# Kernel tuning notes

Hardware: AMD Instinct MI355X
Metric: run time of the kernel (lower is better)

## Reference

```python
"""Hybrid YOCO-style decoder trunk: RWKV-7 time-mixing layers (self-decoder half) followed by
MoBA block-sparse attention layers (cross-decoder half) that all read ONE shared K/V produced
from the residual stream after the last RWKV-7 layer (including its FFN). Every sub-layer is a
pre-RMSNorm, adaLN-modulated (shift/scale/gate from a per-sequence conditioning vector c)
residual branch. Channel mixer: dense SwiGLU. Softmax attention is NoPE with per-head QK RMS-norm.

Inputs:  x (BATCH, SEQ, D_MODEL) float32, c (BATCH, D_MODEL) float32, plus parameters.
Output:  (BATCH, SEQ, D_MODEL).
"""
import jax, jax.numpy as jnp
from jax import lax

D_MODEL = 1024
BATCH = 4
SEQ = 8192
DEPTH = 2

N_A_LAYERS = max(1, DEPTH // 2)
N_B_LAYERS = DEPTH - N_A_LAYERS
HEAD_DIM = 64
N_HEADS_A = D_MODEL // HEAD_DIM
N_HEADS_B = D_MODEL // HEAD_DIM
DECAY_LORA = 64
AAA_LORA = 64
GATE_LORA = 160
N_SHIFT_MIX = 6
FFN_HIDDEN = -(-8 * D_MODEL // (3 * 256)) * 256
MOBA_BLOCK = 256
MOBA_TOPK = 3
Q_CHUNK = 16
NORM_EPS = 1e-6
GN_EPS = 64e-5
L2_EPS = 1e-12


def rms_norm(x, g):
    xf = x.astype(jnp.float32)
    y = xf * lax.rsqrt(jnp.mean(xf * xf, axis=-1, keepdims=True) + NORM_EPS)
    return (y * g.astype(jnp.float32)).astype(x.dtype)


def ada_params(c, w, b, n):
    m = jax.nn.silu(c) @ w + b
    return jnp.split(m[:, None, :], n, axis=-1)


def swiglu(h, w_gate, w_up, w_down):
    return (jax.nn.silu(h @ w_gate) * (h @ w_up)) @ w_down


def _rwkv7_step(S, inp):
    r, w, k, v, a, b = inp
    sa = jnp.einsum('bhij,bhj->bhi', S, a)
    S = S * w[:, :, None, :] + sa[..., None] * b[:, :, None, :] + v[..., None] * k[:, :, None, :]
    y = jnp.einsum('bhij,bhj->bhi', S, r)
    return S, y


def rwkv7_time_mix(h, mu, w_rkv, w0, w1, w2, a0, a1, a2, g1, g2, k_k, k_a, r_k, lnx_g, lnx_b, w_o):
    B, T, D = h.shape
    H, N = N_HEADS_A, HEAD_DIM
    heads = lambda z: z.reshape(B, T, H, N)
    h_prev = jnp.pad(h, ((0, 0), (1, 0), (0, 0)))[:, :-1]
    xs = h[None] + (h_prev - h)[None] * mu[:, None, None, :]
    r, k, v = jnp.einsum('sbtd,sde->sbte', xs[:3], w_rkv)
    xw, xa, xg = xs[3], xs[4], xs[5]
    w = -jax.nn.softplus(-(w0 + jnp.tanh(xw @ w1) @ w2)) - 0.5
    a = jax.nn.sigmoid(a0 + (xa @ a1) @ a2)
    g = jax.nn.sigmoid(xg @ g1) @ g2
    kk = heads(k * k_k).astype(jnp.float32)
    kk = kk / jnp.maximum(jnp.sqrt(jnp.sum(kk * kk, axis=-1, keepdims=True)), L2_EPS)
    k = k * (1 + (a - 1) * k_a)
    decay = jnp.exp(-jnp.exp(w.astype(jnp.float32)))
    tm = lambda z: heads(z).astype(jnp.float32).transpose(1, 0, 2, 3)
    kk_t = kk.transpose(1, 0, 2, 3)
    seqs = (tm(r), tm(decay), tm(k), tm(v), -kk_t, kk_t * tm(a))
    S0 = jnp.zeros((B, H, N, N), jnp.float32)
    _, y = lax.scan(_rwkv7_step, S0, seqs)
    y = y.transpose(1, 0, 2, 3)
    mean = jnp.mean(y, axis=-1, keepdims=True)
    var = jnp.mean(jnp.square(y - mean), axis=-1, keepdims=True)
    yn = ((y - mean) * lax.rsqrt(var + GN_EPS)).reshape(B, T, D)
    yn = (yn * lnx_g.astype(jnp.float32) + lnx_b.astype(jnp.float32)).astype(h.dtype)
    bonus = jnp.sum(heads(r) * heads(k) * r_k, axis=-1, keepdims=True) * heads(v)
    return ((yn + bonus.reshape(B, T, D)) * g) @ w_o


def shared_kv(x, c, kv_norm_g, kv_w_ada, kv_b_ada, kv_w_k, kv_w_v, k_norm_g):
    B, T, D = x.shape
    H, HD = N_HEADS_B, HEAD_DIM
    shift, scale = ada_params(c, kv_w_ada, kv_b_ada, 2)
    h = rms_norm(x, kv_norm_g) * (1 + scale) + shift
    k = rms_norm((h @ kv_w_k).reshape(B, T, H, HD), k_norm_g)
    v = (h @ kv_w_v).reshape(B, T, H, HD)
    nb = -(-T // MOBA_BLOCK)
    pad = nb * MOBA_BLOCK - T
    to_blocks = lambda z: jnp.pad(z, ((0, 0), (0, pad), (0, 0), (0, 0))).reshape(
        B, nb, MOBA_BLOCK, H, HD).transpose(0, 3, 1, 2, 4)
    kb, vb = to_blocks(k), to_blocks(v)
    kmean = jnp.mean(kb.astype(jnp.float32), axis=3).astype(kb.dtype)
    return kb, vb, kmean


def moba_attention(h, w_q, q_norm_g, kb, vb, kmean, w_o):
    B, T, D = h.shape
    H, HD = N_HEADS_B, HEAD_DIM
    nb = kb.shape[2]
    topk = min(MOBA_TOPK, nb)
    nc = T // Q_CHUNK
    sm_scale = HEAD_DIM ** -0.5
    q = rms_norm((h @ w_q).reshape(B, T, H, HD), q_norm_g)
    q_chunks = q.reshape(B, nc, Q_CHUNK, H, HD).transpose(1, 0, 3, 2, 4)
    bi = jnp.arange(B)[:, None, None, None]
    hi = jnp.arange(H)[None, :, None, None]
    slot = jnp.arange(topk)
    blocks = jnp.arange(nb)
    key_off = jnp.arange(MOBA_BLOCK)
    q_off = jnp.arange(Q_CHUNK)

    def chunk(args):
        qc, ci = args
        t0 = ci * Q_CHUNK
        blk = t0 // MOBA_BLOCK
        gate = jnp.einsum('bhqd,bhnd->bhqn', qc, kmean).astype(jnp.float32)
        gate = jnp.where(blocks < blk, gate, -jnp.inf)
        _, idx = lax.top_k(gate, topk)
        k_sel = kb[bi, hi, idx]
        v_sel = vb[bi, hi, idx]
        s_sel = jnp.einsum('bhqd,bhqskd->bhqsk', qc, k_sel).astype(jnp.float32) * sm_scale
        s_sel = jnp.where((slot < blk)[:, None], s_sel, -jnp.inf)
        k_own = lax.dynamic_index_in_dim(kb, blk, axis=2, keepdims=False)
        v_own = lax.dynamic_index_in_dim(vb, blk, axis=2, keepdims=False)
        s_own = jnp.einsum('bhqd,bhkd->bhqk', qc, k_own).astype(jnp.float32) * sm_scale
        causal = (blk * MOBA_BLOCK + key_off)[None, :] <= (t0 + q_off)[:, None]
        s_own = jnp.where(causal, s_own, -jnp.inf)
        s = jnp.concatenate([s_sel.reshape(B, H, Q_CHUNK, topk * MOBA_BLOCK), s_own], axis=-1)
        p = jax.nn.softmax(s, axis=-1).astype(vb.dtype)
        p_sel = p[..., :topk * MOBA_BLOCK].reshape(B, H, Q_CHUNK, topk, MOBA_BLOCK)
        p_own = p[..., topk * MOBA_BLOCK:]
        return (jnp.einsum('bhqsk,bhqskd->bhqd', p_sel, v_sel)
                + jnp.einsum('bhqk,bhkd->bhqd', p_own, v_own))

    o = lax.map(chunk, (q_chunks, jnp.arange(nc)))
    o = o.transpose(1, 0, 3, 2, 4).reshape(B, T, D)
    return o @ w_o


def setup_inputs(seed: int = 0) -> dict:
    key = jax.random.key(seed)
    ks = iter(jax.random.split(key, 40))
    f32 = jnp.float32
    D, F, NA, NBL, HD = D_MODEL, FFN_HIDDEN, N_A_LAYERS, N_B_LAYERS, HEAD_DIM
    nrm = lambda shape, s: jax.random.normal(next(ks), shape, f32) * s
    uni = lambda shape, lo, hi: jax.random.uniform(next(ks), shape, f32, lo, hi)
    return {
        "x": nrm((BATCH, SEQ, D), 1.0),
        "c": nrm((BATCH, D), 1.0),
        "norm_g": 1.0 + nrm((DEPTH, 2, D), 0.1),
        "w_ada": nrm((DEPTH, 2, D, 3 * D), 0.5 * D ** -0.5),
        "b_ada": nrm((DEPTH, 2, 3 * D), 0.02),
        "rw_mu": uni((NA, N_SHIFT_MIX, D), 0.0, 1.0),
        "rw_w_rkv": nrm((NA, 3, D, D), D ** -0.5),
        "rw_w0": uni((NA, D), -6.0, 0.0),
        "rw_w1": nrm((NA, D, DECAY_LORA), D ** -0.5),
        "rw_w2": nrm((NA, DECAY_LORA, D), 0.5 * DECAY_LORA ** -0.5),
        "rw_a0": nrm((NA, D), 0.5),
        "rw_a1": nrm((NA, D, AAA_LORA), D ** -0.5),
        "rw_a2": nrm((NA, AAA_LORA, D), AAA_LORA ** -0.5),
        "rw_g1": nrm((NA, D, GATE_LORA), D ** -0.5),
        "rw_g2": nrm((NA, GATE_LORA, D), GATE_LORA ** -0.5),
        "rw_k_k": 0.85 + nrm((NA, D), 0.1),
        "rw_k_a": 1.0 + nrm((NA, D), 0.1),
        "rw_r_k": nrm((NA, N_HEADS_A, HD), 0.1),
        "rw_lnx_g": 1.0 + nrm((NA, D), 0.1),
        "rw_lnx_b": nrm((NA, D), 0.02),
        "rw_w_o": nrm((NA, D, D), D ** -0.5),
        "ffn_w_gate": nrm((DEPTH, D, F), D ** -0.5),
        "ffn_w_up": nrm((DEPTH, D, F), D ** -0.5),
        "ffn_w_down": nrm((DEPTH, F, D), F ** -0.5),
        "kv_norm_g": 1.0 + nrm((D,), 0.1),
        "kv_w_ada": nrm((D, 2 * D), 0.5 * D ** -0.5),
        "kv_b_ada": nrm((2 * D,), 0.02),
        "kv_w_k": nrm((D, D), D ** -0.5),
        "kv_w_v": nrm((D, D), D ** -0.5),
        "k_norm_g": 1.0 + nrm((HD,), 0.1),
        "mb_w_q": nrm((NBL, D, D), D ** -0.5),
        "mb_q_norm_g": 1.0 + nrm((NBL, HD), 0.1),
        "mb_w_o": nrm((NBL, D, D), D ** -0.5),
    }


def reference(x, c, norm_g, w_ada, b_ada, rw_mu, rw_w_rkv, rw_w0, rw_w1, rw_w2, rw_a0, rw_a1, rw_a2,
              rw_g1, rw_g2, rw_k_k, rw_k_a, rw_r_k, rw_lnx_g, rw_lnx_b, rw_w_o,
              ffn_w_gate, ffn_w_up, ffn_w_down, kv_norm_g, kv_w_ada, kv_b_ada, kv_w_k, kv_w_v,
              k_norm_g, mb_w_q, mb_q_norm_g, mb_w_o):
    kb = vb = kmean = None
    for i in range(DEPTH):
        shift, scale, gate = ada_params(c, w_ada[i, 0], b_ada[i, 0], 3)
        h = rms_norm(x, norm_g[i, 0]) * (1 + scale) + shift
        if i < N_A_LAYERS:
            j = i
            mix = rwkv7_time_mix(h, rw_mu[j], rw_w_rkv[j], rw_w0[j], rw_w1[j], rw_w2[j],
                                 rw_a0[j], rw_a1[j], rw_a2[j], rw_g1[j], rw_g2[j],
                                 rw_k_k[j], rw_k_a[j], rw_r_k[j], rw_lnx_g[j], rw_lnx_b[j], rw_w_o[j])
        else:
            j = i - N_A_LAYERS
            mix = moba_attention(h, mb_w_q[j], mb_q_norm_g[j], kb, vb, kmean, mb_w_o[j])
        x = x + gate * mix
        shift, scale, gate = ada_params(c, w_ada[i, 1], b_ada[i, 1], 3)
        h = rms_norm(x, norm_g[i, 1]) * (1 + scale) + shift
        x = x + gate * swiglu(h, ffn_w_gate[i], ffn_w_up[i], ffn_w_down[i])
        if i == N_A_LAYERS - 1:
            kb, vb, kmean = shared_kv(x, c, kv_norm_g, kv_w_ada, kv_b_ada, kv_w_k, kv_w_v, k_norm_g)
    return x
```

## Files before the change

kernel.hip:

```cpp
#include <hip/hip_runtime.h>
#include <hip/hip_cooperative_groups.h>
#include <cstdio>
namespace cg = cooperative_groups;

typedef unsigned short u16;
typedef __attribute__((ext_vector_type(8))) short bf16x8;
typedef __attribute__((ext_vector_type(4))) float f32x4;

#ifndef SINGLE_LAUNCH
#define SINGLE_LAUNCH 1
#endif

constexpr int NT = 512;
constexpr int NWV = 8;
constexpr int DM = 1024, NB = 4, TT = 8192, MT = NB * TT, FF = 2816, NH = 16;
constexpr int MODLD = 14336;
constexpr size_t MiB = 1u << 20;
constexpr size_t M1 = 1048576;

constexpr size_t WT_RKV = 0;
constexpr size_t WT_W1 = WT_RKV + 3 * M1;
constexpr size_t WT_A1 = WT_W1 + 256 * 1024;
constexpr size_t WT_G1 = WT_A1 + 256 * 1024;
constexpr size_t WT_W2 = WT_G1 + 256 * 1024;
constexpr size_t WT_A2 = WT_W2 + 256 * 1024;
constexpr size_t WT_G2 = WT_A2 + 256 * 1024;
constexpr size_t WT_WO = WT_G2 + 256 * 1024;
constexpr size_t WT_GU = WT_WO + M1;
constexpr size_t WT_DN = WT_GU + 2 * 5632 * 1024;
constexpr size_t WT_KVK = WT_DN + 2 * 1024 * 2816;
constexpr size_t WT_KVV = WT_KVK + M1;
constexpr size_t WT_Q = WT_KVV + M1;
constexpr size_t WT_MBO = WT_Q + M1;
constexpr size_t WT_END = WT_MBO + M1;
static_assert(WT_END * 2 <= 52 * MiB, "wt region");
constexpr size_t OFF_MOD = 52 * MiB;
constexpr size_t OFF_CNT = OFF_MOD + 4 * MODLD * 4;
constexpr size_t OFF_KMEAN = OFF_CNT + 2048 * 4;
constexpr size_t OFF_LSE = 53 * MiB;
constexpr size_t OFF_SLOT0 = 64 * MiB;
#define SLOT(i) (OFF_SLOT0 + (size_t)(i) * 64 * MiB)
#define DSLOT(p, i) ((unsigned char*)(p).out + (size_t)(i) * 64 * MiB)

constexpr int STG_LD = 132;
constexpr int STG_BYTES = 128 * STG_LD * 4;
constexpr int SMEM_BYTES = 2 * STG_BYTES + 256;

struct Params {
  const float* in[33];
  float* out;
  unsigned char* ws;
};

typedef __bf16 bf2v __attribute__((ext_vector_type(2)));
typedef float f2v __attribute__((ext_vector_type(2)));
__device__ __forceinline__ unsigned pack2(float a, float b) {
  f2v f = {a, b};
  bf2v r = __builtin_convertvector(f, bf2v);
  return __builtin_bit_cast(unsigned, r);
}
__device__ __forceinline__ u16 f2bf(float f) { return (u16)(pack2(f, 0.f) & 0xffffu); }
__device__ __forceinline__ float bf2f(u16 h) { return __uint_as_float(((unsigned)h) << 16); }
__device__ __forceinline__ float bflo(unsigned x) { return __uint_as_float(x << 16); }
__device__ __forceinline__ float bfhi(unsigned x) { return __uint_as_float(x & 0xffff0000u); }
__device__ __forceinline__ float frcp_(float x) { return __builtin_amdgcn_rcpf(x); }
__device__ __forceinline__ float sigmoidf_(float x) { return frcp_(1.f + __expf(-x)); }
__device__ __forceinline__ float siluf_(float x) { return x * frcp_(1.f + __expf(-x)); }
__device__ __forceinline__ float tanhf_(float x) { return 1.f - 2.f * frcp_(1.f + __expf(2.f * x)); }

template <int CTRL>
__device__ __forceinline__ float dppf(float x) {
  return __int_as_float(__builtin_amdgcn_update_dpp(0, __float_as_int(x), CTRL, 0xF, 0xF, true));
}
__device__ __forceinline__ float allreduce16(float x) {
  x += dppf<0xB1>(x);
  x += dppf<0x4E>(x);
  x += dppf<0x124>(x);
  x += dppf<0x128>(x);
  return x;
}
__device__ __forceinline__ float wave_sum(float x) {
#pragma unroll
  for (int o = 32; o >= 1; o >>= 1) x += __shfl_xor(x, o);
  return x;
}

__device__ __forceinline__ void unpack8(uint4 u, float* f) {
  f[0] = bflo(u.x); f[1] = bfhi(u.x); f[2] = bflo(u.y); f[3] = bfhi(u.y);
  f[4] = bflo(u.z); f[5] = bfhi(u.z); f[6] = bflo(u.w); f[7] = bfhi(u.w);
}
__device__ __forceinline__ uint4 pack8(const float* f) {
  uint4 o; o.x = pack2(f[0], f[1]); o.y = pack2(f[2], f[3]); o.z = pack2(f[4], f[5]); o.w = pack2(f[6], f[7]); return o;
}

struct TJob { const float* src; u16* dst; int K, N, Kp, Np, mode, which; };

__device__ __forceinline__ TJob get_job(const Params& p, int j) {
  u16* wt = (u16*)p.ws;
  TJob t;
// ... 83 lines not shown
        *(uint4*)(t.dst + (size_t)drow * t.Kp + k0 + kk0) = pack8(f);
      }
      __syncthreads();
      t = tn; n0 = n0n; k0 = k0n; it = itn;
    }
  }
  for (; it < total + NADA; it += gridDim.x) {
    {
      const int a = it - total;
      const int ncol0 = a * 64;
      const float* W; const float* bias; int ldw, nl0;
      if (ncol0 < 12288) {
        int g = ncol0 / 3072;
        W = p.in[3] + (size_t)g * 1024 * 3072; bias = p.in[4] + g * 3072; ldw = 3072; nl0 = ncol0 - g * 3072;
      } else {
        W = p.in[25]; bias = p.in[26]; ldw = 2048; nl0 = ncol0 - 12288;
      }
      float* sc = (float*)smem;
      float* red = (float*)(smem + 16384);
      const float* c = p.in[1];
      for (int i = tid; i < 4096; i += NT) sc[i] = siluf_(c[i]);
      __syncthreads();
      const int w = tid >> 6, lane = tid & 63;
      float a0 = 0, a1 = 0, a2 = 0, a3 = 0;
      const float* wp = W + (size_t)(w * 128) * ldw + nl0 + lane;
#pragma unroll 8
      for (int k = 0; k < 128; ++k) {
        float wv = wp[(size_t)k * ldw];
        int kk = w * 128 + k;
        a0 += sc[kk] * wv; a1 += sc[1024 + kk] * wv; a2 += sc[2048 + kk] * wv; a3 += sc[3072 + kk] * wv;
      }
      red[(w * 4 + 0) * 64 + lane] = a0; red[(w * 4 + 1) * 64 + lane] = a1;
      red[(w * 4 + 2) * 64 + lane] = a2; red[(w * 4 + 3) * 64 + lane] = a3;
      __syncthreads();
      if (tid < 256) {
        int b = tid >> 6;
        float s = 0.f;
#pragma unroll
        for (int ww = 0; ww < 8; ++ww) s += red[(ww * 4 + b) * 64 + lane];
        float* mod = (float*)(p.ws + OFF_MOD);
        mod[b * MODLD + ncol0 + lane] = s + bias[nl0 + lane];
      }
      __syncthreads();
    }
  }
}

__device__ __forceinline__ void phase_norm(const float* __restrict__ x, const float* __restrict__ g1, const float* __restrict__ mod,
                           int sh1, int sc1, u16* __restrict__ o1,
                           const float* __restrict__ g2, int sh2, int sc2, u16* __restrict__ o2) {
  const int lane = threadIdx.x & 63;
  const int gw = blockIdx.x * NWV + (threadIdx.x >> 6);
  const int nw = gridDim.x * NWV;
  auto ldrow = [&](int row, float4* v) {
    const float* xp = x + (size_t)row * DM;
#pragma unroll
    for (int ch = 0; ch < 2; ++ch) {
      const int col = (lane + 64 * ch) * 8;
      v[2 * ch] = *(const float4*)(xp + col); v[2 * ch + 1] = *(const float4*)(xp + col + 4);
    }
  };
  auto emit = [&](const float* xv, float rs, const float* gp, const float* shp, const float* scp, u16* op) {
    float4 g0 = *(const float4*)gp, g1_ = *(const float4*)(gp + 4);
    float4 s0 = *(const float4*)shp, s1 = *(const float4*)(shp + 4);
    float4 c0 = *(const float4*)scp, c1 = *(const float4*)(scp + 4);
    const float gg[8] = {g0.x, g0.y, g0.z, g0.w, g1_.x, g1_.y, g1_.z, g1_.w};
    const float sh[8] = {s0.x, s0.y, s0.z, s0.w, s1.x, s1.y, s1.z, s1.w};
    const float sc[8] = {c0.x, c0.y, c0.z, c0.w, c1.x, c1.y, c1.z, c1.w};
    float o[8];
#pragma unroll
    for (int e = 0; e < 8; ++e) o[e] = xv[e] * rs * gg[e] * (1.f + sc[e]) + sh[e];
    *(uint4*)op = pack8(o);
  };
  float4 v[4];
  int row = gw;
  if (row < MT) ldrow(row, v);
  for (; row < MT; row += nw) {
    float4 vn[4];
    const int rn = row + nw;
    ldrow(rn < MT ? rn : row, vn);
    __builtin_amdgcn_sched_barrier(0);
    float ss = 0.f;
#pragma unroll
    for (int i = 0; i < 4; ++i) ss += v[i].x * v[i].x + v[i].y * v[i].y + v[i].z * v[i].z + v[i].w * v[i].w;
    ss = wave_sum(ss);
    const float rs = rsqrtf(ss * (1.f / DM) + 1e-6f);
    const float* mb = mod + (size_t)(row >> 13) * MODLD;
#pragma unroll
    for (int ch = 0; ch < 2; ++ch) {
      const int col = (lane + 64 * ch) * 8;
      const float xv[8] = {v[2 * ch].x, v[2 * ch].y, v[2 * ch].z, v[2 * ch].w, v[2 * ch + 1].x, v[2 * ch + 1].y, v[2 * ch + 1].z, v[2 * ch + 1].w};
      emit(xv, rs, g1 + col, mb + sh1 + col, mb + sc1 + col, o1 + (size_t)row * DM + col);
      if (o2) emit(xv, rs, g2 + col, mb + sh2 + col, mb + sc2 + col, o2 + (size_t)row * DM + col);
    }
#pragma unroll
    for (int i = 0; i < 4; ++i) v[i] = vn[i];
  }
}

__device__ __forceinline__ void phase_norm_xs(const Params& p) {
  const float* x = p.in[0];
  const float* g1 = p.in[2];
  const float* mod = (const float*)(p.ws + OFF_MOD);
  const float* mu = p.in[5];
  const int lane = threadIdx.x & 63;
  const int gw = blockIdx.x * NWV + (threadIdx.x >> 6);
  const int nw = gridDim.x * NWV;
  float muv[6][2][8];
#pragma unroll
  for (int ch = 0; ch < 2; ++ch) {
    const int col = (lane + 64 * ch) * 8;
#pragma unroll
    for (int s6 = 0; s6 < 6; ++s6) {
      float4 m0 = *(const float4*)(mu + s6 * DM + col), m1 = *(const float4*)(mu + s6 * DM + col + 4);
      muv[s6][ch][0] = m0.x; muv[s6][ch][1] = m0.y; muv[s6][ch][2] = m0.z; muv[s6][ch][3] = m0.w;
      muv[s6][ch][4] = m1.x; muv[s6][ch][5] = m1.y; muv[s6][ch][6] = m1.z; muv[s6][ch][7] = m1.w;
    }
  }
  auto ldrow = [&](int row, float4* v, float4* u) {
    const bool first = (row & (TT - 1)) == 0;
    const float* xp = x + (size_t)row * DM;
    const float* xq = x + (size_t)(first ? row : row - 1) * DM;
#pragma unroll
    for (int ch = 0; ch < 2; ++ch) {
      const int col = (lane + 64 * ch) * 8;
      v[2 * ch] = *(const float4*)(xp + col); v[2 * ch + 1] = *(const float4*)(xp + col + 4);
      u[2 * ch] = *(const float4*)(xq + col); u[2 * ch + 1] = *(const float4*)(xq + col + 4);
    }
  };
  float4 v[4], u[4];
  int row = gw;
  if (row < MT) ldrow(row, v, u);
  for (; row < MT; row += nw) {
    float4 vn[4], un[4];
    const int rn = row + nw;
    ldrow(rn < MT ? rn : row, vn, un);
    __builtin_amdgcn_sched_barrier(0);
    const bool first = (row & (TT - 1)) == 0;
    float ss = 0.f, st = 0.f;
#pragma unroll
    for (int i = 0; i < 4; ++i) {
      ss += v[i].x * v[i].x + v[i].y * v[i].y + v[i].z * v[i].z + v[i].w * v[i].w;
      st += u[i].x * u[i].x + u[i].y * u[i].y + u[i].z * u[i].z + u[i].w * u[i].w;
    }
    ss = wave_sum(ss); st = wave_sum(st);
    const float rs = rsqrtf(ss * (1.f / DM) + 1e-6f);
    const float rt = first ? 0.f : rsqrtf(st * (1.f / DM) + 1e-6f);
    const float* mb = mod + (size_t)(row >> 13) * MODLD;
#pragma unroll
    for (int ch = 0; ch < 2; ++ch) {
      const int col = (lane + 64 * ch) * 8;
      float4 sh0 = *(const float4*)(mb + col), sh1 = *(const float4*)(mb + col + 4);
      float4 sc0 = *(const float4*)(mb + 1024 + col), sc1 = *(const float4*)(mb + 1024 + col + 4);
      float4 gm0 = *(const float4*)(g1 + col), gm1 = *(const float4*)(g1 + col + 4);
      const float gmv[8] = {gm0.x, gm0.y, gm0.z, gm0.w, gm1.x, gm1.y, gm1.z, gm1.w};
      const float sh[8] = {sh0.x, sh0.y, sh0.z, sh0.w, sh1.x, sh1.y, sh1.z, sh1.w};
      const float sc[8] = {sc0.x, sc0.y, sc0.z, sc0.w, sc1.x, sc1.y, sc1.z, sc1.w};
      const float xv[8] = {v[2 * ch].x, v[2 * ch].y, v[2 * ch].z, v[2 * ch].w, v[2 * ch + 1].x, v[2 * ch + 1].y, v[2 * ch + 1].z, v[2 * ch + 1].w};
      const float uv[8] = {u[2 * ch].x, u[2 * ch].y, u[2 * ch].z, u[2 * ch].w, u[2 * ch + 1].x, u[2 * ch + 1].y, u[2 * ch + 1].z, u[2 * ch + 1].w};
      float h[8], d[8];
#pragma unroll
      for (int e = 0; e < 8; ++e) {
        const float gg = gmv[e] * (1.f + sc[e]);
        h[e] = xv[e] * rs * gg + sh[e];
        const float q = first ? 0.f : (uv[e] * rt * gg + sh[e]);
        d[e] = q - h[e];
      }
#pragma unroll
      for (int s6 = 0; s6 < 6; ++s6) {
        float o[8];
#pragma unroll
        for (int e = 0; e < 8; ++e) o[e] = h[e] + d[e] * muv[s6][ch][e];
        *(uint4*)((u16*)(p.ws + SLOT(s6)) + (size_t)row * DM + col) = pack8(o);
      }
    }
#pragma unroll
    for (int i = 0; i < 4; ++i) { v[i] = vn[i]; u[i] = un[i]; }
  }
}

enum { EPI_BF16 = 0, EPI_TANH, EPI_SIG, EPI_DECAY, EPI_AK, EPI_RESID, EPI_SWIGLU, EPI_HEADNORM, EPI_VT };
struct Epi {
  u16* o16; float* o32; const float* res; const float* gate; int ldo;
  const float* v0; const float* v1; const float* v2;
  u16* kbuf; u16* kkbuf; u16* abbuf;
};

constexpr int G_BK = 64, G_HALF = 128, G_HT = G_HALF * G_BK;

__device__ __forceinline__ int lds_byte(int r, int c) {
  int st = (r >> 4) * 2 + (c >> 5), rr = r & 15, cc = c & 31, ob = rr * 64 + cc * 2;
  return st * 1024 + (ob ^ (((ob >> 9) & 1) << 5));
}
__device__ __forceinline__ void stage_rc(int b, int& R, int& C) {
  int st = b / 1024, sb = b % 1024, swz = sb ^ (((sb >> 9) & 1) << 5);
  R = (st >> 1) * 16 + swz / 64; C = (st & 1) * 32 + (swz % 64) / 2;
}

#define IS(x) ((((EPISET) >> (x)) & 1) && epi == (x))
template <int EPISET>
__device__ __forceinline__ void gemm_tile(const u16* __restrict__ A, const u16* __restrict__ Bt, const int K,
                                          const int brow, const int bcol, const int epi, const Epi& e, unsigned char* smem) {
  u16* shm = (u16*)smem;
#define SA(b, h) (shm + ((b) * 2 + (h)) * G_HT)
#define SB(b, h) (shm + (4 + (b) * 2 + (h)) * G_HT)
#define STAGE(P, BASE, br, kt) do { const char* _gb = (const char*)((BASE) + (long)(br) * K + (long)(kt) * G_BK); \
      __builtin_amdgcn_global_load_lds((const unsigned*)(_gb + (size_t)voff), \
        (__attribute__((address_space(3))) unsigned*)((char*)(P) + threadIdx.x * 16), 16, 0, 0); \
      __builtin_amdgcn_global_load_lds((const unsigned*)(_gb + (size_t)K * 128 + (size_t)voff), \
        (__attribute__((address_space(3))) unsigned*)((char*)(P) + threadIdx.x * 16 + 8192), 16, 0, 0); } while (0)
#define LDA(dst, b, h) for (int m = 0; m < 4; ++m) for (int k = 0; k < 2; ++k) \
    dst[m][k] = *reinterpret_cast<const bf16x8*>((char*)SA(b, h) + lds_byte(wr * 64 + m * 16 + fr, k * 32 + fq * 8))
#define LDB(dst, b, h) for (int n = 0; n < 2; ++n) for (int k = 0; k < 2; ++k) \
    dst[n][k] = *reinterpret_cast<const bf16x8*>((char*)SB(b, h) + lds_byte(wc * 32 + n * 16 + fr, k * 32 + fq * 8))
#define MMA(ai, bj, At_, Bt_) do { __builtin_amdgcn_s_setprio(1); \
    for (int m = 0; m < 4; ++m) for (int n = 0; n < 2; ++n) for (int k = 0; k < 2; ++k) \
      acc[ai][bj][m][n] = __builtin_amdgcn_mfma_f32_16x16x32_bf16(At_[m][k], Bt_[n][k], acc[ai][bj][m][n], 0, 0, 0); \
    __builtin_amdgcn_s_setprio(0); } while (0)
#define WAIT_V(n) asm volatile("s_waitcnt vmcnt(" #n ")" ::: "memory")
#define WAIT_L(n) asm volatile("s_waitcnt lgkmcnt(" #n ")" ::: "memory")
#define BAR __builtin_amdgcn_s_barrier()
#define SCHED __builtin_amdgcn_sched_barrier(0)
  const int tid = threadIdx.x;
  const int wid = tid >> 6, lane = tid & 63, wr = wid >> 2, wc = wid & 3, fr = lane & 15, fq = lane >> 4;
  f32x4 acc[2][2][4][2] = {};
  bf16x8 At[4][2], B0[2][2], B1[2][2];
  int nt = K / G_BK;
  asm volatile("" : "+s"(nt));
  unsigned voff;
  { int _r, _c; stage_rc(tid * 16, _r, _c); voff = (unsigned)(_r * K + _c) * 2u; }
  __syncthreads();
  STAGE(SB(0, 0), Bt, bcol, 0); STAGE(SA(0, 0), A, brow, 0);
  STAGE(SB(0, 1), Bt, bcol + G_HALF, 0); STAGE(SA(0, 1), A, brow + G_HALF, 0);
  if (wr == 1) BAR;
  WAIT_V(4); BAR;
  STAGE(SB(1, 0), Bt, bcol, 1); STAGE(SA(1, 0), A, brow, 1); STAGE(SB(1, 1), Bt, bcol + G_HALF, 1);
  WAIT_V(6); BAR;
#pragma unroll 1
  for (int t = 0; t < nt - 2; t += 2) {
    LDB(B0, 0, 0); SCHED; LDA(At, 0, 0); STAGE(SA(1, 1), A, brow + G_HALF, t + 1);
    WAIT_L(8); BAR; WAIT_L(0); MMA(0, 0, At, B0); BAR; SCHED;
    LDB(B1, 0, 1); STAGE(SB(0, 0), Bt, bcol, t + 2);
    BAR; WAIT_L(0); MMA(0, 1, At, B1); BAR;
    LDA(At, 0, 1); STAGE(SA(0, 0), A, brow, t + 2);
    BAR; WAIT_L(0); MMA(1, 0, At, B0); BAR; SCHED;
    STAGE(SB(0, 1), Bt, bcol + G_HALF, t + 2);
    WAIT_V(6); BAR; MMA(1, 1, At, B1); BAR;
    LDB(B0, 1, 0); SCHED; LDA(At, 1, 0); STAGE(SA(0, 1), A, brow + G_HALF, t + 2);
    WAIT_L(8); BAR; WAIT_L(0); MMA(0, 0, At, B0); BAR; SCHED;
    LDB(B1, 1, 1); STAGE(SB(1, 0), Bt, bcol, t + 3);
    BAR; WAIT_L(0); MMA(0, 1, At, B1); BAR;
    LDA(At, 1, 1); STAGE(SA(1, 0), A, brow, t + 3);
    BAR; WAIT_L(0); MMA(1, 0, At, B0); BAR; SCHED;
    STAGE(SB(1, 1), Bt, bcol + G_HALF, t + 3);
    WAIT_V(6); BAR; MMA(1, 1, At, B1); BAR;
  }
  { LDB(B0, 0, 0); LDA(At, 0, 0); STAGE(SA(1, 1), A, brow + G_HALF, nt - 1);
    BAR; WAIT_L(0); MMA(0, 0, At, B0); BAR;
    LDB(B1, 0, 1); BAR; WAIT_L(0); MMA(0, 1, At, B1); BAR;
    LDA(At, 0, 1); WAIT_V(4); BAR; WAIT_L(0); MMA(1, 0, At, B0); MMA(1, 1, At, B1); BAR; }
  { LDB(B0, 1, 0); LDA(At, 1, 0); WAIT_V(2); BAR; WAIT_L(0); MMA(0, 0, At, B0); BAR;
    LDB(B1, 1, 1); WAIT_V(0); BAR; WAIT_L(0); MMA(0, 1, At, B1); BAR;
    LDA(At, 1, 1); BAR; WAIT_L(0); MMA(1, 0, At, B0); MMA(1, 1, At, B1); BAR; }
  if (wr == 0) BAR;
#undef SA
#undef SB
#undef STAGE
#undef LDA
#undef LDB
#undef MMA
#undef WAIT_V
#undef WAIT_L
#undef BAR
#undef SCHED

  int tid_e;
  asm volatile("v_mov_b32 %0, %1" : "=v"(tid_e) : "v"(tid));
  const int wid_e = tid_e >> 6, lane_e = tid_e & 63, wr_e = wid_e >> 2, wc_e = wid_e & 3, fr_e = lane_e & 15, fq_e = lane_e >> 4;
#pragma unroll
  for (int ai = 0; ai < 2; ++ai)
#pragma unroll
    for (int bj = 0; bj < 2; ++bj) {
      float* stg = (float*)(smem + ((ai * 2 + bj) & 1) * STG_BYTES);
      if (IS(EPI_VT)) {
#pragma unroll
        for (int m = 0; m < 4; ++m)
#pragma unroll
          for (int n = 0; n < 2; ++n) {
            f32x4 a4 = acc[ai][bj][m][n];
            *(float4*)(stg + (wc_e * 32 + n * 16 + fr_e) * STG_LD + wr_e * 64 + m * 16 + fq_e * 4) = make_float4(a4[0], a4[1], a4[2], a4[3]);
          }
      } else {
#pragma unroll
        for (int m = 0; m < 4; ++m)
#pragma unroll
          for (int n = 0; n < 2; ++n)
#pragma unroll
            for (int j = 0; j < 4; ++j)
              stg[(wr_e * 64 + m * 16 + fq_e * 4 + j) * STG_LD + wc_e * 32 + n * 16 + fr_e] = acc[ai][bj][m][n][j];
      }
      __syncthreads();
      const int r0 = brow + ai * 128, c0 = bcol + bj * 128;
      if (IS(EPI_SWIGLU)) {
#pragma unroll
        for (int i = 0; i < 2; ++i) {
          const int item = tid_e + NT * i;
          const int row = item >> 3, o0 = (item & 7) * 8;
          const int gc = (o0 >> 4) * 32 + (o0 & 15);
          const float* sp = stg + row * STG_LD + gc;
          float4 g0 = *(const float4*)(sp), g1 = *(const float4*)(sp + 4);
          float4 u0 = *(const float4*)(sp + 16), u1 = *(const float4*)(sp + 20);
          float o[8] = {siluf_(g0.x) * u0.x, siluf_(g0.y) * u0.y, siluf_(g0.z) * u0.z, siluf_(g0.w) * u0.w,
                        siluf_(g1.x) * u1.x, siluf_(g1.y) * u1.y, siluf_(g1.z) * u1.z, siluf_(g1.w) * u1.w};
          *(uint4*)(e.o16 + (size_t)(r0 + row) * FF + (c0 >> 1) + o0) = pack8(o);
        }
      } else if (IS(EPI_VT)) {
#pragma unroll 1
        for (int i = 0; i < 4; ++i) {
          const int item = tid_e + NT * i;
          const int kg = item & 15, dl = item >> 4;
          const float* sp = stg + dl * STG_LD + kg * 8;
          float4 a = *(const float4*)sp, b4 = *(const float4*)(sp + 4);
          float o[8] = {a.x, a.y, a.z, a.w, b4.x, b4.y, b4.z, b4.w};
          const int tok = r0 + kg * 8;
          const int b = tok >> 13, t = tok & (TT - 1), nblk = t >> 8, key = t & 255;
          const int col = c0 + dl, h = col >> 6, d = col & 63;
          *(uint4*)(e.o16 + ((size_t)(((b * 16 + h) * 32 + nblk) * 64 + d)) * 256 + key) = pack8(o);
        }
      } else {
#pragma unroll 1
        for (int i = 0; i < 4; ++i) {
          const int row = (tid_e >> 4) + 32 * i, cg = tid_e & 15;
          const float* sp = stg + row * STG_LD + cg * 8;
          float4 a = *(const float4*)sp, b4 = *(const float4*)(sp + 4);
          float v[8] = {a.x, a.y, a.z, a.w, b4.x, b4.y, b4.z, b4.w};
          const int grow = r0 + row, gcol = c0 + cg * 8;
          if (IS(EPI_BF16) || IS(EPI_TANH) || IS(EPI_SIG)) {
#pragma unroll
            for (int q = 0; q < 8; ++q) {
              if (IS(EPI_TANH)) v[q] = tanhf_(v[q]);
              if (IS(EPI_SIG)) v[q] = sigmoidf_(v[q]);
            }
            *(uint4*)(e.o16 + (size_t)grow * e.ldo + gcol) = pack8(v);
          } else if (IS(EPI_DECAY)) {
            float4 w0a = *(const float4*)(e.v0 + gcol), w0b = *(const float4*)(e.v0 + gcol + 4);
            float w0[8] = {w0a.x, w0a.y, w0a.z, w0a.w, w0b.x, w0b.y, w0b.z, w0b.w};
            float o[8];
#pragma unroll
            for (int q = 0; q < 8; ++q) {
              o[q] = __expf(-0.60653066f * sigmoidf_(w0[q] + v[q]));
            }
            float* op = e.o32 + (size_t)grow * DM + gcol;
            *(float4*)op = make_float4(o[0], o[1], o[2], o[3]);
            *(float4*)(op + 4) = make_float4(o[4], o[5], o[6], o[7]);
          } else if (IS(EPI_AK)) {
            const size_t off = (size_t)grow * DM + gcol;
            float kv[8]; unpack8(*(const uint4*)(e.kbuf + off), kv);
            float4 t0 = *(const float4*)(e.v0 + gcol), t1 = *(const float4*)(e.v0 + gcol + 4);
            float a0[8] = {t0.x, t0.y, t0.z, t0.w, t1.x, t1.y, t1.z, t1.w};
            t0 = *(const float4*)(e.v1 + gcol); t1 = *(const float4*)(e.v1 + gcol + 4);
            float kkc[8] = {t0.x, t0.y, t0.z, t0.w, t1.x, t1.y, t1.z, t1.w};
            t0 = *(const float4*)(e.v2 + gcol); t1 = *(const float4*)(e.v2 + gcol + 4);
            float kac[8] = {t0.x, t0.y, t0.z, t0.w, t1.x, t1.y, t1.z, t1.w};
            float kkv[8], ss = 0.f;
#pragma unroll
            for (int q = 0; q < 8; ++q) { kkv[q] = kv[q] * kkc[q]; ss += kkv[q] * kkv[q]; }
            ss += __shfl_xor(ss, 1); ss += __shfl_xor(ss, 2); ss += __shfl_xor(ss, 4);
            const float inv = fminf(__builtin_amdgcn_rsqf(ss), 1e12f);
            float o1[8], o2[8], o3[8];
#pragma unroll
            for (int q = 0; q < 8; ++q) {
              const float aa = sigmoidf_(a0[q] + v[q]);
              const float kkn = kkv[q] * inv;
              o1[q] = kv[q] * (1.f + (aa - 1.f) * kac[q]);
              o2[q] = kkn;
              o3[q] = kkn * aa;
            }
            *(uint4*)(e.kbuf + off) = pack8(o1);
            *(uint4*)(e.kkbuf + off) = pack8(o2);
            *(uint4*)(e.abbuf + off) = pack8(o3);
          } else if (IS(EPI_RESID)) {
            const size_t off = (size_t)grow * DM + gcol;
            const float* gp = e.gate + (size_t)(grow >> 13) * MODLD + gcol;
            float4 r0v = *(const float4*)(e.res + off), r1v = *(const float4*)(e.res + off + 4);
            float4 g0 = *(const float4*)gp, g1 = *(const float4*)(gp + 4);
            *(float4*)(e.o32 + off) = make_float4(r0v.x + g0.x * v[0], r0v.y + g0.y * v[1], r0v.z + g0.z * v[2], r0v.w + g0.w * v[3]);
            *(float4*)(e.o32 + off + 4) = make_float4(r1v.x + g1.x * v[4], r1v.y + g1.y * v[5], r1v.z + g1.z * v[6], r1v.w + g1.w * v[7]);
          } else if (IS(EPI_HEADNORM)) {
            float ss = 0.f;
#pragma unroll
            for (int q = 0; q < 8; ++q) ss += v[q] * v[q];
            ss += __shfl_xor(ss, 1); ss += __shfl_xor(ss, 2); ss += __shfl_xor(ss, 4);
            const float rs = rsqrtf(ss * (1.f / 64.f) + 1e-6f);
            float4 t0 = *(const float4*)(e.v0 + (gcol & 63)), t1 = *(const float4*)(e.v0 + (gcol & 63) + 4);
            float gn[8] = {t0.x, t0.y, t0.z, t0.w, t1.x, t1.y, t1.z, t1.w};
#pragma unroll
            for (int q = 0; q < 8; ++q) v[q] = v[q] * rs * gn[q];
            *(uint4*)(e.o16 + (size_t)grow * DM + gcol) = pack8(v);
          }
        }
      }
    }
}

__device__ __forceinline__ int tile_remap(int i) {
  const int G = gridDim.x;
  const int b = i % G, r = i / G;
  const int per = G >> 3;
  return r * G + (b & 7) * per + (b >> 3);
}

typedef float v2f __attribute__((ext_vector_type(2)));
constexpr int SC_TC = 16;
constexpr int SC_BUF = 5 * SC_TC * 64 * 4 + SC_TC * 16 * 4;
struct ScanRegs { uint4 a, b; float4 d; uint2 v; };

__device__ __forceinline__ void phase_scan(const Params& p, unsigned char* smem) {
  if (blockIdx.x >= 256) return;
  const int sb = blockIdx.x, bh = sb & 63, rg = sb >> 6;
  const int b = bh >> 4, h = bh & 15;
  const size_t base = (size_t)b * TT * DM + h * 64;
  const u16* Rb = (const u16*)(p.ws + SLOT(6));
  const u16* Kb = (const u16*)DSLOT(p, 0);
  const u16* Vb = (const u16*)DSLOT(p, 1);
  const u16* KKb = (const u16*)(p.ws + SLOT(3));
  const u16* ABb = (const u16*)(p.ws + SLOT(4));
  const float* DECb = (const float*)(p.ws + SLOT(1));
  u16* Yb = (u16*)(p.ws + SLOT(0));
  if (threadIdx.x >= 256) {
    const int tid = threadIdx.x - 256;
    const int ls = (tid & 127) >> 3, lc8 = tid & 7, pair = tid >> 7;
    const u16* pa = (pair ? KKb : Rb) + base + (size_t)ls * DM + lc8 * 8;
    const u16* pb = (pair ? ABb : Kb) + base + (size_t)ls * DM + lc8 * 8;
    const float* pd = DECb + base + (size_t)(tid >> 4) * DM + (tid & 15) * 4;
    const u16* pv = Vb + base + (size_t)((tid & 63) >> 2) * DM + rg * 16 + (tid & 3) * 4;
    auto gload = [&](ScanRegs& R, int t0) {
      const size_t o = (size_t)t0 * DM;
      R.a = *(const uint4*)(pa + o);
      R.b = *(const uint4*)(pb + o);
      R.d = *(const float4*)(pd + o);
      R.v = *(const uint2*)(pv + o);
    };
    auto lstore = [&](const ScanRegs& R, int buf) {
      float* L = (float*)(smem + buf * SC_BUF);
      float* la = L + (pair ? 2 : 0) * (SC_TC * 64) + ls * 64 + lc8 * 8;
      float* lb = L + (pair ? 3 : 1) * (SC_TC * 64) + ls * 64 + lc8 * 8;
      const float sg = pair ? -1.f : 1.f;
      *(float4*)(la) = make_float4(sg * bflo(R.a.x), sg * bfhi(R.a.x), sg * bflo(R.a.y), sg * bfhi(R.a.y));
      *(float4*)(la + 4) = make_float4(sg * bflo(R.a.z), sg * bfhi(R.a.z), sg * bflo(R.a.w), sg * bfhi(R.a.w));
      *(float4*)(lb) = make_float4(bflo(R.b.x), bfhi(R.b.x), bflo(R.b.y), bfhi(R.b.y));
      *(float4*)(lb + 4) = make_float4(bflo(R.b.z), bfhi(R.b.z), bflo(R.b.w), bfhi(R.b.w));
      *(float4*)(L + 4 * (SC_TC * 64) + (tid >> 4) * 64 + (tid & 15) * 4) = R.d;
      if (tid < 64) *(float4*)(L + 5 * (SC_TC * 64) + (tid >> 2) * 16 + (tid & 3) * 4) = make_float4(bflo(R.v.x), bfhi(R.v.x), bflo(R.v.y), bfhi(R.v.y));
    };
    ScanRegs X, Y;
    gload(X, 0);
// ... 460 lines not shown
    const int s = tile >> 9, rem = tile & 511, mt = rem >> 2, nt = rem & 3;
    Epi e{};
    e.o16 = (s == 0) ? (u16*)(p.ws + SLOT(6)) : (u16*)DSLOT(p, s - 1); e.ldo = DM;
    gemm_tile<EB(EPI_BF16)>((const u16*)(p.ws + SLOT(s)), wt + WT_RKV + (size_t)s * M1, DM, mt * 256, nt * 256, EPI_BF16, e, smem);
  }
}

__device__ __forceinline__ void phase_lora1(const Params& p, unsigned char* smem) {
  const u16* wt = (const u16*)p.ws;
  u16* lora = (u16*)(p.ws + SLOT(0));
  TILE_LOOP(384) {
    const int tile = _i;
    if (tile >= 384) continue;
    const int j = tile >> 7, mt = tile & 127;
    Epi e{};
    e.o16 = lora + (size_t)j * MT * 256; e.ldo = 256;
    const u16* A = (const u16*)(p.ws + SLOT(3 + j));
    const u16* B = wt + WT_W1 + (size_t)j * 256 * 1024;
    const int epi = (j == 0) ? EPI_TANH : (j == 1) ? EPI_BF16 : EPI_SIG;
    gemm_tile<EB(EPI_TANH) | EB(EPI_BF16) | EB(EPI_SIG)>(A, B, DM, mt * 256, 0, epi, e, smem);
  }
}

__device__ __forceinline__ void phase_lora2(const Params& p, unsigned char* smem) {
  const u16* wt = (const u16*)p.ws;
  const u16* lora = (const u16*)(p.ws + SLOT(0));
  TILE_LOOP(1536) {
    const int tile = tile_remap(_i);
    if (tile >= 1536) continue;
    const int which = tile >> 9, rem = tile & 511, mt = rem >> 2, nt = rem & 3;
    Epi e{};
    e.o32 = (float*)(p.ws + SLOT(1));
    e.v0 = (which == 0) ? p.in[7] : p.in[10]; e.v1 = p.in[15]; e.v2 = p.in[16];
    e.kbuf = (u16*)DSLOT(p, 0); e.kkbuf = (u16*)(p.ws + SLOT(3)); e.abbuf = (u16*)(p.ws + SLOT(4));
    e.o16 = (u16*)(p.ws + SLOT(5)); e.ldo = DM;
    const int epi = (which == 0) ? EPI_DECAY : (which == 1) ? EPI_AK : EPI_BF16;
    gemm_tile<EB(EPI_DECAY) | EB(EPI_AK) | EB(EPI_BF16)>(lora + (size_t)which * MT * 256, wt + WT_W2 + (size_t)which * 256 * 1024, 256,
                                                        mt * 256, nt * 256, epi, e, smem);
  }
}

__device__ __forceinline__ void phase_resid(const Params& p, const u16* A, int K, const u16* Bt, const float* res, float* out, int gate_off, unsigned char* smem) {
  const float* mod = (const float*)(p.ws + OFF_MOD);
  TILE_LOOP(512) {
    const int tile = tile_remap(_i);
    if (tile >= 512) continue;
    const int mt = tile >> 2, nt = tile & 3;
    Epi e{};
    e.o32 = out; e.res = res; e.gate = mod + gate_off;
    gemm_tile<EB(EPI_RESID)>(A, Bt, K, mt * 256, nt * 256, EPI_RESID, e, smem);
  }
}

__device__ __forceinline__ void phase_ffn_up(const Params& p, const u16* A, const u16* Bt, u16* act, unsigned char* smem) {
  TILE_LOOP(128 * 22) {
    const int tile = tile_remap(_i);
    if (tile >= 128 * 22) continue;
    const int st = tile >> 5, w = tile & 31;
    int mt2, nt2;
    if (st < 80) { mt2 = (st / 5) * 8 + (w >> 2); nt2 = (st % 5) * 4 + (w & 3); }
    else { mt2 = (st - 80) * 16 + (w >> 1); nt2 = 20 + (w & 1); }
    Epi e{};
    e.o16 = act;
    gemm_tile<EB(EPI_SWIGLU)>(A, Bt, DM, mt2 * 256, nt2 * 256, EPI_SWIGLU, e, smem);
  }
}

__device__ __forceinline__ void phase_qkv(const Params& p, unsigned char* smem) {
  const u16* wt = (const u16*)p.ws;
  TILE_LOOP(1536) {
    const int tile = tile_remap(_i);
    if (tile >= 1536) continue;
    const int which = tile >> 9, rem = tile & 511, mt = rem >> 2, nt = rem & 3;
    Epi e{};
    e.o16 = (u16*)(p.ws + (which == 0 ? SLOT(1) : which == 1 ? SLOT(2) : SLOT(4)));
    e.v0 = (which == 0) ? p.in[29] : p.in[31];
    const u16* A = (const u16*)(p.ws + (which == 2 ? SLOT(3) : SLOT(0)));
    const u16* B = wt + WT_KVK + (size_t)which * M1;
    const int epi = (which == 1) ? EPI_VT : EPI_HEADNORM;
    gemm_tile<EB(EPI_HEADNORM) | EB(EPI_VT)>(A, B, DM, mt * 256, nt * 256, epi, e, smem);
  }
}

constexpr int NPHASES = 21;
#ifdef ONLY_PHASE
#define PEN(k) ((k) == ONLY_PHASE)
#else
#define PEN(k) true
#endif
#define RUN(k, call) if (ph0 <= (k) && (k) < ph1) { if (PEN(k)) { call; } if ((k) + 1 < ph1) grid.sync(); }

__global__ void __launch_bounds__(512, 2) mega(Params p, int ph0, int ph1) {
  __shared__ __attribute__((aligned(16))) unsigned char smem[SMEM_BYTES];
  cg::grid_group grid = cg::this_grid();
  const float* mod = (const float*)(p.ws + OFF_MOD);
  const u16* wt = (const u16*)p.ws;
  RUN(0, phase_prep(p, smem))
  RUN(1, phase_norm_xs(p))
  RUN(2, phase_rkv(p, smem))
  RUN(3, phase_lora1(p, smem))
  RUN(4, phase_lora2(p, smem))
  RUN(5, phase_scan(p, smem))
  RUN(6, phase_gn(p))
  RUN(7, phase_resid(p, (const u16*)(p.ws + SLOT(0)), DM, wt + WT_WO, p.in[0], (float*)(p.ws + SLOT(1)), 2048, smem))
  RUN(8, phase_norm((const float*)(p.ws + SLOT(1)), p.in[2] + 1024, mod, 3072, 3072 + 1024, (u16*)(p.ws + SLOT(3)), nullptr, 0, 0, nullptr))
  RUN(9, phase_ffn_up(p, (const u16*)(p.ws + SLOT(3)), wt + WT_GU, (u16*)(p.ws + SLOT(4)), smem))
  RUN(10, phase_resid(p, (const u16*)(p.ws + SLOT(4)), FF, wt + WT_DN, (const float*)(p.ws + SLOT(1)), p.out, 3072 + 2048, smem))
  RUN(11, phase_norm(p.out, p.in[24], mod, 12288, 12288 + 1024, (u16*)(p.ws + SLOT(0)), p.in[2] + 2048, 6144, 6144 + 1024, (u16*)(p.ws + SLOT(3))))
  RUN(12, phase_qkv(p, smem))
  RUN(13, phase_kmean(p))
  RUN(14, phase_gate(p))
  RUN(15, phase_attn<false>(p, smem))
  RUN(16, phase_attn<true>(p, smem))
  RUN(17, phase_resid(p, (const u16*)(p.ws + SLOT(4)), DM, wt + WT_MBO, p.out, p.out, 6144 + 2048, smem))
  RUN(18, phase_norm(p.out, p.in[2] + 3072, mod, 9216, 9216 + 1024, (u16*)(p.ws + SLOT(0)), nullptr, 0, 0, nullptr))
  RUN(19, phase_ffn_up(p, (const u16*)(p.ws + SLOT(0)), wt + WT_GU + (size_t)5632 * 1024, (u16*)(p.ws + SLOT(1)), smem))
  RUN(20, phase_resid(p, (const u16*)(p.ws + SLOT(1)), FF, wt + WT_DN + (size_t)1024 * 2816, p.out, p.out, 9216 + 2048, smem))
}
// ... 28 lines not shown
```

Baseline: 4.218 ms.

## Prefetch next FFN-up tile's first K-stage during epilogue; simplify norm phase

The FFN up-projection tile loop now issues the first K-stage global-to-LDS loads for the next tile while the current tile's last epilogue quarter is being written out. The last quarter stages into a separate LDS region, so shared memory grows to 160 KiB. The goal is to hide the pipeline fill latency between consecutive GEMM tiles. Separately, the RMS-norm phase drops its manual next-row register prefetch in favour of a simpler loop with float4-per-lane loads and uint2 stores, which changes the memory access pattern and may lose some latency hiding.

```diff
diff --git a/kernel.hip b/kernel.hip
--- a/kernel.hip
+++ b/kernel.hip
@@ -44,7 +44,7 @@
 
 constexpr int STG_LD = 132;
 constexpr int STG_BYTES = 128 * STG_LD * 4;
-constexpr int SMEM_BYTES = 2 * STG_BYTES + 256;
+constexpr int SMEM_BYTES = 163840;
 
 struct Params {
   const float* in[33];
@@ -234,49 +234,39 @@
   const int lane = threadIdx.x & 63;
   const int gw = blockIdx.x * NWV + (threadIdx.x >> 6);
   const int nw = gridDim.x * NWV;
-  auto ldrow = [&](int row, float4* v) {
-    const float* xp = x + (size_t)row * DM;
-#pragma unroll
-    for (int ch = 0; ch < 2; ++ch) {
-      const int col = (lane + 64 * ch) * 8;
-      v[2 * ch] = *(const float4*)(xp + col); v[2 * ch + 1] = *(const float4*)(xp + col + 4);
-    }
-  };
-  auto emit = [&](const float* xv, float rs, const float* gp, const float* shp, const float* scp, u16* op) {
-    float4 g0 = *(const float4*)gp, g1_ = *(const float4*)(gp + 4);
-    float4 s0 = *(const float4*)shp, s1 = *(const float4*)(shp + 4);
-    float4 c0 = *(const float4*)scp, c1 = *(const float4*)(scp + 4);
-    const float gg[8] = {g0.x, g0.y, g0.z, g0.w, g1_.x, g1_.y, g1_.z, g1_.w};
-    const float sh[8] = {s0.x, s0.y, s0.z, s0.w, s1.x, s1.y, s1.z, s1.w};
-    const float sc[8] = {c0.x, c0.y, c0.z, c0.w, c1.x, c1.y, c1.z, c1.w};
-    float o[8];
-#pragma unroll
-    for (int e = 0; e < 8; ++e) o[e] = xv[e] * rs * gg[e] * (1.f + sc[e]) + sh[e];
-    *(uint4*)op = pack8(o);
-  };
-  float4 v[4];
-  int row = gw;
-  if (row < MT) ldrow(row, v);
-  for (; row < MT; row += nw) {
-    float4 vn[4];
-    const int rn = row + nw;
-    ldrow(rn < MT ? rn : row, vn);
-    __builtin_amdgcn_sched_barrier(0);
+  for (int row = gw; row < MT; row += nw) {
+    const float4* xp = (const float4*)(x + (size_t)row * DM);
+    float4 v[4];
     float ss = 0.f;
 #pragma unroll
-    for (int i = 0; i < 4; ++i) ss += v[i].x * v[i].x + v[i].y * v[i].y + v[i].z * v[i].z + v[i].w * v[i].w;
+    for (int i = 0; i < 4; ++i) {
+      v[i] = xp[lane + 64 * i];
+      ss += v[i].x * v[i].x + v[i].y * v[i].y + v[i].z * v[i].z + v[i].w * v[i].w;
+    }
     ss = wave_sum(ss);
     const float rs = rsqrtf(ss * (1.f / DM) + 1e-6f);
-    const float* mb = mod + (size_t)(row >> 13) * MODLD;
-#pragma unroll
-    for (int ch = 0; ch < 2; ++ch) {
-      const int col = (lane + 64 * ch) * 8;
-      const float xv[8] = {v[2 * ch].x, v[2 * ch].y, v[2 * ch].z, v[2 * ch].w, v[2 * ch + 1].x, v[2 * ch + 1].y, v[2 * ch + 1].z, v[2 * ch + 1].w};
-      emit(xv, rs, g1 + col, mb + sh1 + col, mb + sc1 + col, o1 + (size_t)row * DM + col);
-      if (o2) emit(xv, rs, g2 + col, mb + sh2 + col, mb + sc2 + col, o2 + (size_t)row * DM + col);
-    }
-#pragma unroll
-    for (int i = 0; i < 4; ++i) v[i] = vn[i];
+    const int b = row >> 13;
+    const float* mb = mod + (size_t)b * MODLD;
+#pragma unroll
+    for (int i = 0; i < 4; ++i) {
+      const int c = (lane + 64 * i) * 4;
+      float4 gg = *(const float4*)(g1 + c);
+      float4 sh = *(const float4*)(mb + sh1 + c);
+      float4 sc = *(const float4*)(mb + sc1 + c);
+      uint2 o;
+      o.x = pack2(v[i].x * rs * gg.x * (1.f + sc.x) + sh.x, v[i].y * rs * gg.y * (1.f + sc.y) + sh.y);
+      o.y = pack2(v[i].z * rs * gg.z * (1.f + sc.z) + sh.z, v[i].w * rs * gg.w * (1.f + sc.w) + sh.w);
+      *(uint2*)(o1 + (size_t)row * DM + c) = o;
+      if (o2) {
+        float4 gg2 = *(const float4*)(g2 + c);
+        float4 sh_ = *(const float4*)(mb + sh2 + c);
+        float4 sc_ = *(const float4*)(mb + sc2 + c);
+        uint2 q;
+        q.x = pack2(v[i].x * rs * gg2.x * (1.f + sc_.x) + sh_.x, v[i].y * rs * gg2.y * (1.f + sc_.y) + sh_.y);
+        q.y = pack2(v[i].z * rs * gg2.z * (1.f + sc_.z) + sh_.z, v[i].w * rs * gg2.w * (1.f + sc_.w) + sh_.w);
+        *(uint2*)(o2 + (size_t)row * DM + c) = q;
+      }
+    }
   }
 }
 
@@ -380,9 +370,10 @@
 }
 
 #define IS(x) ((((EPISET) >> (x)) & 1) && epi == (x))
-template <int EPISET>
+template <int EPISET, bool PF = false>
 __device__ __forceinline__ void gemm_tile(const u16* __restrict__ A, const u16* __restrict__ Bt, const int K,
-                                          const int brow, const int bcol, const int epi, const Epi& e, unsigned char* smem) {
+                                          const int brow, const int bcol, const int epi, const Epi& e, unsigned char* smem,
+                                          const bool pf_first = true, const bool pf_next = false, const int nbrow = 0, const int nbcol = 0) {
   u16* shm = (u16*)smem;
 #define SA(b, h) (shm + ((b) * 2 + (h)) * G_HT)
 #define SB(b, h) (shm + (4 + (b) * 2 + (h)) * G_HT)
@@ -411,9 +402,13 @@
   asm volatile("" : "+s"(nt));
   unsigned voff;
   { int _r, _c; stage_rc(tid * 16, _r, _c); voff = (unsigned)(_r * K + _c) * 2u; }
-  __syncthreads();
-  STAGE(SB(0, 0), Bt, bcol, 0); STAGE(SA(0, 0), A, brow, 0);
-  STAGE(SB(0, 1), Bt, bcol + G_HALF, 0); STAGE(SA(0, 1), A, brow + G_HALF, 0);
+  if (!PF || pf_first) {
+    __syncthreads();
+    STAGE(SB(0, 0), Bt, bcol, 0); STAGE(SA(0, 0), A, brow, 0);
+    STAGE(SB(0, 1), Bt, bcol + G_HALF, 0); STAGE(SA(0, 1), A, brow + G_HALF, 0);
+  } else {
+    WAIT_L(0); BAR;
+  }
   if (wr == 1) BAR;
   WAIT_V(4); BAR;
   STAGE(SB(1, 0), Bt, bcol, 1); STAGE(SA(1, 0), A, brow, 1); STAGE(SB(1, 1), Bt, bcol + G_HALF, 1);
@@ -445,16 +440,6 @@
     LDB(B1, 1, 1); WAIT_V(0); BAR; WAIT_L(0); MMA(0, 1, At, B1); BAR;
     LDA(At, 1, 1); BAR; WAIT_L(0); MMA(1, 0, At, B0); MMA(1, 1, At, B1); BAR; }
   if (wr == 0) BAR;
-#undef SA
-#undef SB
-#undef STAGE
-#undef LDA
-#undef LDB
-#undef MMA
-#undef WAIT_V
-#undef WAIT_L
-#undef BAR
-#undef SCHED
 
   int tid_e;
   asm volatile("v_mov_b32 %0, %1" : "=v"(tid_e) : "v"(tid));
@@ -463,14 +448,16 @@
   for (int ai = 0; ai < 2; ++ai)
 #pragma unroll
     for (int bj = 0; bj < 2; ++bj) {
-      float* stg = (float*)(smem + ((ai * 2 + bj) & 1) * STG_BYTES);
+      const bool lastq = PF && (ai * 2 + bj) == 3;
+      float* stg = lastq ? (float*)(smem + 98304) : (float*)(smem + ((ai * 2 + bj) & 1) * STG_BYTES);
+      const int LD = lastq ? 128 : STG_LD;
       if (IS(EPI_VT)) {
 #pragma unroll
         for (int m = 0; m < 4; ++m)
 #pragma unroll
           for (int n = 0; n < 2; ++n) {
             f32x4 a4 = acc[ai][bj][m][n];
-            *(float4*)(stg + (wc_e * 32 + n * 16 + fr_e) * STG_LD + wr_e * 64 + m * 16 + fq_e * 4) = make_float4(a4[0], a4[1], a4[2], a4[3]);
+            *(float4*)(stg + (wc_e * 32 + n * 16 + fr_e) * LD + wr_e * 64 + m * 16 + fq_e * 4) = make_float4(a4[0], a4[1], a4[2], a4[3]);
           }
       } else {
 #pragma unroll
@@ -479,9 +466,13 @@
           for (int n = 0; n < 2; ++n)
 #pragma unroll
             for (int j = 0; j < 4; ++j)
-              stg[(wr_e * 64 + m * 16 + fq_e * 4 + j) * STG_LD + wc_e * 32 + n * 16 + fr_e] = acc[ai][bj][m][n][j];
+              stg[(wr_e * 64 + m * 16 + fq_e * 4 + j) * LD + wc_e * 32 + n * 16 + fr_e] = acc[ai][bj][m][n][j];
       }
       __syncthreads();
+      if (lastq && pf_next) {
+        STAGE(SB(0, 0), Bt, nbcol, 0); STAGE(SA(0, 0), A, nbrow, 0);
+        STAGE(SB(0, 1), Bt, nbcol + G_HALF, 0); STAGE(SA(0, 1), A, nbrow + G_HALF, 0);
+      }
       const int r0 = brow + ai * 128, c0 = bcol + bj * 128;
       if (IS(EPI_SWIGLU)) {
 #pragma unroll
@@ -489,7 +480,7 @@
           const int item = tid_e + NT * i;
           const int row = item >> 3, o0 = (item & 7) * 8;
           const int gc = (o0 >> 4) * 32 + (o0 & 15);
-          const float* sp = stg + row * STG_LD + gc;
+          const float* sp = stg + row * LD + gc;
           float4 g0 = *(const float4*)(sp), g1 = *(const float4*)(sp + 4);
           float4 u0 = *(const float4*)(sp + 16), u1 = *(const float4*)(sp + 20);
           float o[8] = {siluf_(g0.x) * u0.x, siluf_(g0.y) * u0.y, siluf_(g0.z) * u0.z, siluf_(g0.w) * u0.w,
@@ -501,7 +492,7 @@
         for (int i = 0; i < 4; ++i) {
           const int item = tid_e + NT * i;
           const int kg = item & 15, dl = item >> 4;
-          const float* sp = stg + dl * STG_LD + kg * 8;
+          const float* sp = stg + dl * LD + kg * 8;
           float4 a = *(const float4*)sp, b4 = *(const float4*)(sp + 4);
           float o[8] = {a.x, a.y, a.z, a.w, b4.x, b4.y, b4.z, b4.w};
           const int tok = r0 + kg * 8;
@@ -513,7 +504,7 @@
 #pragma unroll 1
         for (int i = 0; i < 4; ++i) {
           const int row = (tid_e >> 4) + 32 * i, cg = tid_e & 15;
-          const float* sp = stg + row * STG_LD + cg * 8;
+          const float* sp = stg + row * LD + cg * 8;
           float4 a = *(const float4*)sp, b4 = *(const float4*)(sp + 4);
           float v[8] = {a.x, a.y, a.z, a.w, b4.x, b4.y, b4.z, b4.w};
           const int grow = r0 + row, gcol = c0 + cg * 8;
@@ -584,6 +575,17 @@
       }
     }
 }
+
+#undef SA
+#undef SB
+#undef STAGE
+#undef LDA
+#undef LDB
+#undef MMA
+#undef WAIT_V
+#undef WAIT_L
+#undef BAR
+#undef SCHED
 
 __device__ __forceinline__ int tile_remap(int i) {
   const int G = gridDim.x;
@@ -1150,18 +1152,25 @@
   }
 }
 
+__device__ __forceinline__ void ffn_up_coords(int i, int& mt2, int& nt2) {
+  const int tile = tile_remap(i);
+  const int st = tile >> 5, w = tile & 31;
+  if (st < 80) { mt2 = (st / 5) * 8 + (w >> 2); nt2 = (st % 5) * 4 + (w & 3); }
+  else { mt2 = (st - 80) * 16 + (w >> 1); nt2 = 20 + (w & 1); }
+}
 __device__ __forceinline__ void phase_ffn_up(const Params& p, const u16* A, const u16* Bt, u16* act, unsigned char* smem) {
-  TILE_LOOP(128 * 22) {
-    const int tile = tile_remap(_i);
-    if (tile >= 128 * 22) continue;
-    const int st = tile >> 5, w = tile & 31;
-    int mt2, nt2;
-    if (st < 80) { mt2 = (st / 5) * 8 + (w >> 2); nt2 = (st % 5) * 4 + (w & 3); }
-    else { mt2 = (st - 80) * 16 + (w >> 1); nt2 = 20 + (w & 1); }
+  const int G = gridDim.x, total = 128 * 22;
+  for (int i = blockIdx.x; i < total; i += G) {
+    int mt2, nt2, mtn = 0, ntn = 0;
+    ffn_up_coords(i, mt2, nt2);
+    const bool has_next = (i + G) < total;
+    if (has_next) ffn_up_coords(i + G, mtn, ntn);
     Epi e{};
     e.o16 = act;
-    gemm_tile<EB(EPI_SWIGLU)>(A, Bt, DM, mt2 * 256, nt2 * 256, EPI_SWIGLU, e, smem);
-  }
+    gemm_tile<EB(EPI_SWIGLU), true>(A, Bt, DM, mt2 * 256, nt2 * 256, EPI_SWIGLU, e, smem,
+                                    i == (int)blockIdx.x, has_next, mtn * 256, ntn * 256);
+  }
+  __syncthreads();
 }
 
 __device__ __forceinline__ void phase_qkv(const Params& p, unsigned char* smem) {
```

Measured after the change: 4.212 ms, median of 2. No clear change (-0.1%).
